# Kernel tuning notes

Measured on AMD Instinct MI355X. Metric: run time of the kernel, lower is better.

The kernel has to match this reference:

```python
"""Interleaved hybrid streaming-encoder trunk (4 layers).

Layer i uses token mixer (i mod 2): even layers a chunk-causal gMLP spatial
gating unit, odd layers chunked band attention with a learned clipped
relative-position bias. Each layer is pre-RMSNorm + residual, followed by a
pre-RMSNorm SwiGLU FFN + residual. A final RMSNorm closes the trunk.

Inputs:  x (BATCH, SEQ, D_MODEL) float32 plus per-layer parameters.
Output:  (BATCH, SEQ, D_MODEL) float32.
"""
import jax, jax.numpy as jnp
from jax import lax

D_MODEL = 1024
BATCH = 2
SEQ = 8192
DEPTH = 4

CHUNK = 64
N_MIXERS = 2
EPS = 1e-6

SGU_BLOCK = 128
GMLP_HIDDEN = 2 * D_MODEL
SGU_GROUPS = 8
SGU_GROUP_DIM = GMLP_HIDDEN // SGU_GROUPS

N_HEADS = 16
HEAD_DIM = D_MODEL // N_HEADS
LEFT_CHUNKS = 8
BAND = (LEFT_CHUNKS + 1) * CHUNK
REL_MIN = -(CHUNK - 1)
REL_MAX = 128
N_REL = REL_MAX - REL_MIN + 1

D_FF = -(-(8 * D_MODEL) // (3 * 256)) * 256

N_A = (DEPTH + 1) // 2
N_B = DEPTH // 2


def rms_norm(x, g):
    xf = x.astype(jnp.float32)
    y = xf * lax.rsqrt(jnp.mean(xf * xf, axis=-1, keepdims=True) + EPS)
    return (y * g.astype(jnp.float32)).astype(x.dtype)


def gmlp_mixer(h, w_in, v_gain, w_s, b_s, w_out):
    """u * (W_s v + b) with W_s per channel group, block-causal at CHUNK granularity."""
    bsz, seq, _ = h.shape
    uv = jax.nn.gelu(h @ w_in)
    u, v = jnp.split(uv, 2, axis=-1)
    v = rms_norm(v, v_gain)
    nb = seq // SGU_BLOCK
    v = v.reshape(bsz, nb, SGU_BLOCK, SGU_GROUPS, SGU_GROUP_DIM)
    pos = jnp.arange(SGU_BLOCK)
    mask = (pos[None, :] // CHUNK) <= (pos[:, None] // CHUNK)
    w = w_s * mask.astype(w_s.dtype)[None]
    v = jnp.einsum('gpq,bnqgc->bnpgc', w, v) + b_s.T[None, None, :, :, None]
    y = u * v.reshape(bsz, seq, GMLP_HIDDEN)
    return y @ w_out


def chunk_attention(h, w_qkv, rel_bias, w_out):
    """Each CHUNK of queries attends to its own chunk and LEFT_CHUNKS previous chunks."""
    bsz, seq, _ = h.shape
    nc = seq // CHUNK
    qkv = (h @ w_qkv).reshape(bsz, seq, 3, N_HEADS, HEAD_DIM)
    q, k, v = qkv[:, :, 0], qkv[:, :, 1], qkv[:, :, 2]
    pad = LEFT_CHUNKS * CHUNK
    kp = jnp.pad(k, ((0, 0), (pad, 0), (0, 0), (0, 0)))
    vp = jnp.pad(v, ((0, 0), (pad, 0), (0, 0), (0, 0)))
    qi = jnp.arange(CHUNK)[:, None]
    kj = jnp.arange(BAND)[None, :]
    rel_idx = jnp.clip(qi - (kj - pad), REL_MIN, REL_MAX) - REL_MIN
    bias = rel_bias[:, rel_idx].astype(jnp.float32)
    scale = HEAD_DIM ** -0.5

    def one_chunk(c):
        start = c * CHUNK
        qc = lax.dynamic_slice_in_dim(q, start, CHUNK, axis=1)
        kc = lax.dynamic_slice_in_dim(kp, start, BAND, axis=1)
        vc = lax.dynamic_slice_in_dim(vp, start, BAND, axis=1)
        s = jnp.einsum('bqhd,bkhd->bhqk', qc, kc).astype(jnp.float32) * scale + bias
        valid = kj >= pad - start
        s = jnp.where(valid[None, None], s, -jnp.inf)
        p = jax.nn.softmax(s, axis=-1).astype(vc.dtype)
        return jnp.einsum('bhqk,bkhd->bqhd', p, vc)

    o = lax.map(one_chunk, jnp.arange(nc))
    o = jnp.moveaxis(o, 0, 1).reshape(bsz, seq, N_HEADS * HEAD_DIM)
    return o @ w_out


def swiglu(h, w_gate, w_up, w_down):
    return (jax.nn.silu(h @ w_gate) * (h @ w_up)) @ w_down


def setup_inputs(seed: int = 0) -> dict:
    key = jax.random.key(seed)
    ks = jax.random.split(key, 16)
    f32 = jnp.float32

    def nrm(k, shape, scale):
        return jax.random.normal(k, shape, f32) * scale

    return {
        "x": jax.random.normal(ks[0], (BATCH, SEQ, D_MODEL), f32),
        "norm_mix_g": 1.0 + nrm(ks[1], (DEPTH, D_MODEL), 0.05),
        "norm_ffn_g": 1.0 + nrm(ks[2], (DEPTH, D_MODEL), 0.05),
        "final_g": 1.0 + nrm(ks[3], (D_MODEL,), 0.05),
        "a_w_in": nrm(ks[4], (N_A, D_MODEL, 2 * GMLP_HIDDEN), D_MODEL ** -0.5),
        "a_v_gain": 1.0 + nrm(ks[5], (N_A, GMLP_HIDDEN), 0.05),
        "a_w_s": nrm(ks[6], (N_A, SGU_GROUPS, SGU_BLOCK, SGU_BLOCK), 0.5 * SGU_BLOCK ** -0.5),
        "a_b_s": 1.0 + nrm(ks[7], (N_A, SGU_GROUPS, SGU_BLOCK), 0.1),
        "a_w_out": nrm(ks[8], (N_A, GMLP_HIDDEN, D_MODEL), GMLP_HIDDEN ** -0.5),
        "b_w_qkv": nrm(ks[9], (N_B, D_MODEL, 3 * N_HEADS * HEAD_DIM), D_MODEL ** -0.5),
        "b_rel_bias": nrm(ks[10], (N_B, N_HEADS, N_REL), 0.5),
        "b_w_out": nrm(ks[11], (N_B, N_HEADS * HEAD_DIM, D_MODEL), (N_HEADS * HEAD_DIM) ** -0.5),
        "ffn_w_gate": nrm(ks[12], (DEPTH, D_MODEL, D_FF), D_MODEL ** -0.5),
        "ffn_w_up": nrm(ks[13], (DEPTH, D_MODEL, D_FF), D_MODEL ** -0.5),
        "ffn_w_down": nrm(ks[14], (DEPTH, D_FF, D_MODEL), D_FF ** -0.5),
    }


def reference(x, norm_mix_g, norm_ffn_g, final_g, a_w_in, a_v_gain, a_w_s, a_b_s,
              a_w_out, b_w_qkv, b_rel_bias, b_w_out, ffn_w_gate, ffn_w_up, ffn_w_down):
    for i in range(DEPTH):
        j = i // N_MIXERS
        hn = rms_norm(x, norm_mix_g[i])
        if i % N_MIXERS == 0:
            x = x + gmlp_mixer(hn, a_w_in[j], a_v_gain[j], a_w_s[j], a_b_s[j], a_w_out[j])
        else:
            x = x + chunk_attention(hn, b_w_qkv[j], b_rel_bias[j], b_w_out[j])
        hn = rms_norm(x, norm_ffn_g[i])
        x = x + swiglu(hn, ffn_w_gate[i], ffn_w_up[i], ffn_w_down[i])
    return rms_norm(x, final_g)
```

## Files before the change

### kernel.hip

```cpp
#include <hip/hip_runtime.h>
#include <cstdio>
#include <cstdint>
#ifndef PROBE
#define PROBE 0
#endif
namespace pg8 {
#define PG8_LAS __attribute__((address_space(3)))
typedef unsigned short bf16_t;
typedef short bf16x8 __attribute__((ext_vector_type(8)));
typedef float f32x4 __attribute__((ext_vector_type(4)));
typedef unsigned u32x4 __attribute__((ext_vector_type(4)));
constexpr int BM = 256, BK = 64, HALF = 128, HTB = HALF * BK * 2  , STAGE_BYTES = 8 * HTB, NXCD = 8, WGM = 8;

__host__ __device__ __forceinline__ int lds_byte(int r, int c) { const int st = (r >> 4) * 2 + (c >> 5), rr = r & 15, cc = c & 31, ob = rr * 64 + cc * 2; return st * 1024 + (ob ^ (((ob >> 9) & 1) << 5)); }
__host__ __device__ __forceinline__ void stage_rc(int b, int& R, int& C) { const int st = b / 1024, sb = b % 1024, swz = sb ^ (((sb >> 9) & 1) << 5); R = (st >> 1) * 16 + swz / 64; C = (st & 1) * 32 + (swz % 64) / 2; }
__host__ __device__ __forceinline__ int perm32(int rho) { const int n = rho >> 4, i = rho & 15; return 8 * (i >> 2) + 4 * n + (i & 3); }

struct Unit { int pm, pn; };
struct Gemm { const bf16_t* A; const bf16_t* Bt; int M, N, K, lda; };

struct StaticOrder {
    int nM, nN, nwg, G, c;
    __host__ __device__ void init(int M, int N, int G_, int c_) { nM = M / BM; nN = N / BM; nwg = nM * nN; G = G_; c = c_; }
    __host__ __device__ bool next(int i, Unit& u) const {
        const long L = (long)i * G + c; if (L >= nwg) return false;
        int wgid = (int)L; { const int q = nwg / NXCD, r = nwg % NXCD, xcd = wgid % NXCD, off = wgid / NXCD; wgid = (xcd < r ? xcd * (q + 1) : r * (q + 1) + (xcd - r) * q) + off; }
        const int nig = WGM * nN, gid = wgid / nig, fm = gid * WGM, gsz = (nM - fm) < WGM ? (nM - fm) : WGM;
        u.pm = fm + ((wgid % nig) % gsz); u.pn = (wgid % nig) / gsz; return true;
    }
    __device__ __forceinline__ void a_ready(const Unit&) const {}
    __device__ __forceinline__ void done(const Unit&) const {}
};

__device__ __forceinline__ unsigned cvt_pk_bf16(float lo, float hi) { unsigned r; asm volatile("v_cvt_pk_bf16_f32 %0, %1, %2" : "=v"(r) : "v"(lo), "v"(hi)); return r; }
typedef float f32x2 __attribute__((ext_vector_type(2)));
#ifndef STORE_WT
#define STORE_WT 1
#endif
__device__ __forceinline__ void store16(void* p, u32x4 v) {
#if STORE_WT
    asm volatile("global_store_dwordx4 %0, %1, off sc1\n\ts_nop 1" :: "v"(p), "v"(v) : "memory");
#else
    *(u32x4*)p = v;
#endif
}
__device__ __forceinline__ void store16f(void* p, f32x4 v) {
#if STORE_WT
    asm volatile("global_store_dwordx4 %0, %1, off sc1\n\ts_nop 1" :: "v"(p), "v"(v) : "memory");
#else
    *(f32x4*)p = v;
#endif
}
typedef unsigned u32x2 __attribute__((ext_vector_type(2)));
__device__ __forceinline__ void store8(void* p, u32x2 v) {
#if STORE_WT
    asm volatile("global_store_dwordx2 %0, %1, off sc1\n\ts_nop 1" :: "v"(p), "v"(v) : "memory");
#else
    *(u32x2*)p = v;
#endif
}
constexpr int NSLOT_X = 16;
constexpr int NSLOT_V = 32;
__device__ __forceinline__ void row_scales(const float* ss, int row0, int fq, float inv_n, float eps, float (&rs)[2][4]) {
#pragma unroll
    for (int ai = 0; ai < 2; ++ai)
#pragma unroll
        for (int m = 0; m < 4; ++m) {
            const f32x4 v = *(const f32x4*)(ss + (size_t)(row0 + ai * HALF + m * 16) * NSLOT_X + fq * 4);
            float s = (v[0] + v[1]) + (v[2] + v[3]);
            s += __shfl_xor(s, 16); s += __shfl_xor(s, 32);
            rs[ai][m] = __builtin_amdgcn_rsqf(s * inv_n + eps);
        }
}
__device__ __forceinline__ float gelu_tanh(float x) {
    const float t = x * x, u2 = x * (2.302208198f + 0.1029432398f * t);
    const float e = __builtin_amdgcn_exp2f(-u2);
    return x * __builtin_amdgcn_rcpf(1.0f + e);
}
__device__ __forceinline__ float silu_mul(float g, float u) {
    const float e = __builtin_amdgcn_exp2f(g * -1.4426950408889634f);
    return (g * u) * __builtin_amdgcn_rcpf(1.0f + e);
}
struct EpiGeluStats {
    static constexpr bool PERM = true, AFTER_DRAIN = false, PROBE_TWICE = false;
    bf16_t* O; int ldc; const float* xss; float* vss; int vtile0; float eps;
    __device__ __forceinline__ void operator()(const f32x4 (&acc)[2][2][4][2], const Unit& u, int wr, int wc, int fr, int fq) const {
        const int row0 = u.pm * BM + wr * 64 + fr, col0 = u.pn * BM + wc * 32 + 8 * fq;
        float rs[2][4]; row_scales(xss, row0, fq, 1.0f / 1024.0f, eps, rs);
        const bool isv = u.pn >= vtile0;
#pragma unroll
        for (int ai = 0; ai < 2; ++ai)
#pragma unroll
            for (int m = 0; m < 4; ++m) { const int row = row0 + ai * HALF + m * 16; bf16_t* rowp = O + (size_t)row * ldc + col0; const float r = rs[ai][m]; float ssq = 0.f;
#pragma unroll
                for (int bj = 0; bj < 2; ++bj) { f32x4 v0 = acc[ai][bj][m][0] * r, v1 = acc[ai][bj][m][1] * r;
#pragma unroll
                    for (int e = 0; e < 4; ++e) { v0[e] = gelu_tanh(v0[e]); v1[e] = gelu_tanh(v1[e]); }
                    ssq += (v0[0] * v0[0] + v0[1] * v0[1]) + (v0[2] * v0[2] + v0[3] * v0[3]) + (v1[0] * v1[0] + v1[1] * v1[1]) + (v1[2] * v1[2] + v1[3] * v1[3]);
                    u32x4 w; w.x = cvt_pk_bf16(v0[0], v0[1]); w.y = cvt_pk_bf16(v0[2], v0[3]); w.z = cvt_pk_bf16(v1[0], v1[1]); w.w = cvt_pk_bf16(v1[2], v1[3]);
                    store16(rowp + bj * HALF, w); }
                if (isv) { ssq += __shfl_xor(ssq, 16); ssq += __shfl_xor(ssq, 32); if (fq == 0) vss[(size_t)row * NSLOT_V + (u.pn - vtile0) * 4 + wc] = ssq; } }
    }
};
struct EpiSwiglu {
    static constexpr bool PERM = true, AFTER_DRAIN = false, PROBE_TWICE = true;
    bf16_t* O; int ldc; const float* xss; float eps;
    __device__ __forceinline__ void operator()(const f32x4 (&acc)[2][2][4][2], const Unit& u, int wr, int wc, int fr, int fq) const {
        const int row0 = u.pm * BM + wr * 64 + fr, col0 = u.pn * HALF + wc * 32 + 8 * fq;
        float rs[2][4]; row_scales(xss, row0, fq, 1.0f / 1024.0f, eps, rs);
#pragma unroll
        for (int ai = 0; ai < 2; ++ai)
#pragma unroll
            for (int m = 0; m < 4; ++m) { const int row = row0 + ai * HALF + m * 16; const float r = rs[ai][m] * (PROBE == 9 ? 0.5f : 1.0f);
                const f32x4 g0 = acc[ai][0][m][0] * r, g1 = acc[ai][0][m][1] * r, u0 = acc[ai][1][m][0] * r, u1 = acc[ai][1][m][1] * r;
                float o[8];
#pragma unroll
                for (int e = 0; e < 4; ++e) { o[e] = silu_mul(g0[e], u0[e]); o[4 + e] = silu_mul(g1[e], u1[e]); }
                u32x4 w; w.x = cvt_pk_bf16(o[0], o[1]); w.y = cvt_pk_bf16(o[2], o[3]); w.z = cvt_pk_bf16(o[4], o[5]); w.w = cvt_pk_bf16(o[6], o[7]);
                store16(O + (size_t)row * ldc + col0, w); }
    }
};
struct EpiQkv {
    static constexpr bool PERM = true, AFTER_DRAIN = false, PROBE_TWICE = false;
    bf16_t* O; int ldc; size_t split_stride; const float* xss; float eps; float scale0;
    __device__ __forceinline__ void operator()(const f32x4 (&acc)[2][2][4][2], const Unit& u, int wr, int wc, int fr, int fq) const {
        const int t = u.pn >> 2; bf16_t* base = O + (size_t)t * split_stride; const float sc = (t == 0) ? scale0 : 1.0f;
        const int row0 = u.pm * BM + wr * 64 + fr, col0 = (u.pn & 3) * BM + wc * 32 + 8 * fq;
        float rs[2][4]; row_scales(xss, row0, fq, 1.0f / 1024.0f, eps, rs);
#pragma unroll
        for (int ai = 0; ai < 2; ++ai)
#pragma unroll
            for (int m = 0; m < 4; ++m) { const int row = row0 + ai * HALF + m * 16; bf16_t* rowp = base + (size_t)row * ldc + col0; const float r = rs[ai][m] * sc;
#pragma unroll
                for (int bj = 0; bj < 2; ++bj) { const f32x4 v0 = acc[ai][bj][m][0] * r, v1 = acc[ai][bj][m][1] * r;
                    u32x4 w; w.x = cvt_pk_bf16(v0[0], v0[1]); w.y = cvt_pk_bf16(v0[2], v0[3]); w.z = cvt_pk_bf16(v1[0], v1[1]); w.w = cvt_pk_bf16(v1[2], v1[3]);
                    store16(rowp + bj * HALF, w); } }
    }
};
struct EpiResid {
    static constexpr bool PERM = false, AFTER_DRAIN = false, PROBE_TWICE = false;
    const float* base; float* out; bf16_t* xb; float* xss; int ldc;
    __device__ __forceinline__ void operator()(const f32x4 (&acc)[2][2][4][2], const Unit& u, int wr, int wc, int fr, int fq) const {
        typedef unsigned u32x2v __attribute__((ext_vector_type(2)));
        asm volatile("" : "+v"(fr), "+v"(fq));
        const int row0 = u.pm * BM + wr * 64 + fr, col0 = u.pn * BM + wc * 32 + 4 * fq;
#pragma unroll
        for (int ai = 0; ai < 2; ++ai)
#pragma unroll
            for (int m = 0; m < 4; ++m) { const int row = row0 + ai * HALF + m * 16; const size_t off = (size_t)row * ldc + col0; float ssq = 0.f;
#pragma unroll
                for (int bj = 0; bj < 2; ++bj)
#pragma unroll
                    for (int n = 0; n < 2; ++n) { const f32x4 bs = *(const f32x4*)(base + off + bj * HALF + n * 16); const f32x4 o = bs + acc[ai][bj][m][n];
                        *(f32x4*)(out + off + bj * HALF + n * 16) = o; ssq += (o[0] * o[0] + o[1] * o[1]) + (o[2] * o[2] + o[3] * o[3]);
                        u32x2 w; w.x = cvt_pk_bf16(o[0], o[1]); w.y = cvt_pk_bf16(o[2], o[3]); *(u32x2*)(xb + off + bj * HALF + n * 16) = w; }
                ssq += __shfl_xor(ssq, 16); ssq += __shfl_xor(ssq, 32);
                if (fq == 0) xss[(size_t)row * NSLOT_X + u.pn * 4 + wc] = ssq;
                if (m & 1) asm volatile("" ::: "memory"); }
    }
};
template <class Epi, class Sched, bool ALIGN_EPI = false, bool SP2 = false>
__device__ __forceinline__ void gemm_phase(PG8_LAS unsigned char* lds, const Gemm g, const Sched& S, const Epi& E) {
    int tid_ = threadIdx.x; asm volatile("" : "+v"(tid_));
    const int tid = tid_, wid = __builtin_amdgcn_readfirstlane(tid >> 6), lane = tid & 63, wr = wid >> 2, wc = wid & 3, fr = lane & 15, fq = lane >> 4;
    const int K = g.K, nt = K / BK;
    unsigned voffA[2], voffB[2];
#pragma unroll
    for (int i = 0; i < 2; ++i) { int R, C; stage_rc(tid * 16 + i * 8192, R, C); const int Rb = Epi::PERM ? ((R & ~31) + perm32(R & 31)) : R;
        voffA[i] = (unsigned)(R * g.lda + C) * 2u; voffB[i] = (unsigned)(Rb * K + C) * 2u; }
    const size_t kstep = (size_t)(BK * 2);
    const size_t hstep = (size_t)HALF * K * 2;
    const size_t tstep = 2 * hstep; const size_t hstepA = (size_t)HALF * g.lda * 2, tstepA = 2 * hstepA;
    const unsigned ldsw = (unsigned)wid * 1024u;
    const int aoff = lds_byte(wr * 64 + fr, fq * 8), boff = lds_byte(wc * 32 + fr, fq * 8);
#define PG8_SA(b, h) (((b) * 2 + (h)) * HTB)
#define PG8_SB(b, h) ((4 + (b) * 2 + (h)) * HTB)
#define PG8_STAGE(bufoff, gbase, voff) do { _Pragma("unroll") for (int _i = 0; _i < 2; ++_i) \
        __builtin_amdgcn_global_load_lds((const unsigned*)((const char*)(gbase) + (voff)[_i]), (PG8_LAS unsigned*)(lds + (bufoff) + ldsw + _i * 8192), 16, 0, 0); } while (0)
#define PG8_LDA(dst, b, h) do { _Pragma("unroll") for (int m = 0; m < 4; ++m) _Pragma("unroll") for (int k = 0; k < 2; ++k) dst[m][k] = *(const PG8_LAS bf16x8*)(lds + PG8_SA(b, h) + aoff + m * 2048 + k * 1024); } while (0)
#define PG8_LDB(dst, b, h) do { _Pragma("unroll") for (int n = 0; n < 2; ++n) _Pragma("unroll") for (int k = 0; k < 2; ++k) dst[n][k] = *(const PG8_LAS bf16x8*)(lds + PG8_SB(b, h) + boff + n * 2048 + k * 1024); } while (0)
#define PG8_MMA(ai, bj, At, Bt) do { __builtin_amdgcn_s_setprio(1); _Pragma("unroll") for (int m = 0; m < 4; ++m) _Pragma("unroll") for (int n = 0; n < 2; ++n) _Pragma("unroll") for (int k = 0; k < 2; ++k) \
        acc[ai][bj][m][n] = __builtin_amdgcn_mfma_f32_16x16x32_bf16(Bt[n][k], At[m][k], acc[ai][bj][m][n], 0, 0, 0); __builtin_amdgcn_s_setprio(0); } while (0)
#define PG8_WAIT_V(n) asm volatile("s_waitcnt vmcnt(" #n ")" ::: "memory")
#define PG8_WAIT_L(n) asm volatile("s_waitcnt lgkmcnt(" #n ")" ::: "memory")
#define PG8_BAR __builtin_amdgcn_s_barrier()
#define PG8_SCHED __builtin_amdgcn_sched_barrier(0)
    Unit cur, nxt; int ui = 0;
    if (!S.next(0, cur)) return;
    f32x4 acc[2][2][4][2];
#pragma unroll
    for (int a = 0; a < 2; ++a)
#pragma unroll
        for (int b = 0; b < 2; ++b)
#pragma unroll
            for (int m = 0; m < 4; ++m)
#pragma unroll
                for (int n = 0; n < 2; ++n) acc[a][b][m][n] = (f32x4){0.f, 0.f, 0.f, 0.f};
    bf16x8 At[4][2], B0[2][2], B1[2][2];
    const char* cA = (const char*)g.A + (size_t)cur.pm * tstepA; const char* cB = (const char*)g.Bt + (size_t)cur.pn * tstep;
    S.a_ready(cur);
    if constexpr (SP2) {
        PG8_STAGE(PG8_SB(0, 0), cB, voffB); PG8_STAGE(PG8_SB(0, 1), cB + hstep, voffB); PG8_STAGE(PG8_SA(0, 0), cA, voffA); PG8_STAGE(PG8_SA(0, 1), cA + hstepA, voffA);
        if (wr == 1) PG8_BAR;
        PG8_WAIT_V(2); PG8_BAR;
        PG8_STAGE(PG8_SB(1, 0), cB + kstep, voffB); PG8_STAGE(PG8_SA(1, 0), cA + kstep, voffA); PG8_STAGE(PG8_SB(1, 1), cB + hstep + kstep, voffB);
        PG8_WAIT_V(6); PG8_BAR;
    } else {
        PG8_STAGE(PG8_SB(0, 0), cB, voffB); PG8_STAGE(PG8_SA(0, 0), cA, voffA); PG8_STAGE(PG8_SB(0, 1), cB + hstep, voffB); PG8_STAGE(PG8_SA(0, 1), cA + hstepA, voffA);
        if (wr == 1) PG8_BAR;
        PG8_WAIT_V(4); PG8_BAR;
        PG8_STAGE(PG8_SB(1, 0), cB + kstep, voffB); PG8_STAGE(PG8_SA(1, 0), cA + kstep, voffA); PG8_STAGE(PG8_SB(1, 1), cB + hstep + kstep, voffB);
        PG8_WAIT_V(6); PG8_BAR;
    }
    for (;;) {
        const bool has_next = S.next(ui + 1, nxt);
        const char* nA = has_next ? (const char*)g.A + (size_t)nxt.pm * tstepA : cA; const char* nB = has_next ? (const char*)g.Bt + (size_t)nxt.pn * tstep : cB;
        const int ntl = (PROBE == 9 && Epi::PROBE_TWICE) ? 2 * nt : nt;
        for (int t = 0; t < ntl; t += 2) {
            const bool last = (t == ntl - 2);
            const int t1 = (t + 1 >= nt) ? t + 1 - nt : t + 1, t2 = (t + 2 >= nt) ? t + 2 - nt : t + 2;
            const char* a1 = cA + (size_t)t1 * kstep;
            const char* a2 = last ? nA : cA + (size_t)t2 * kstep; const char* b2 = last ? nB : cB + (size_t)t2 * kstep;
            const char* a3 = a2 + kstep; const char* b3 = b2 + kstep;
            if (last && has_next) S.a_ready(nxt);
            if constexpr (SP2) {
            PG8_LDB(B0, 0, 0); PG8_LDB(B1, 0, 1); PG8_SCHED; PG8_LDA(At, 0, 0); PG8_STAGE(PG8_SA(1, 1), a1 + hstepA, voffA);
            PG8_WAIT_V(8); PG8_WAIT_L(0); PG8_BAR; PG8_MMA(0, 0, At, B0); PG8_MMA(0, 1, At, B1); PG8_BAR; PG8_SCHED;
            PG8_LDA(At, 0, 1); PG8_STAGE(PG8_SB(0, 0), b2, voffB); PG8_STAGE(PG8_SB(0, 1), b2 + hstep, voffB); PG8_STAGE(PG8_SA(0, 0), a2, voffA);
            PG8_WAIT_V(8); PG8_WAIT_L(0); PG8_BAR; PG8_MMA(1, 0, At, B0); PG8_MMA(1, 1, At, B1); PG8_BAR; PG8_SCHED;
            PG8_LDB(B0, 1, 0); PG8_LDB(B1, 1, 1); PG8_SCHED; PG8_LDA(At, 1, 0); PG8_STAGE(PG8_SA(0, 1), a2 + hstepA, voffA);
            PG8_WAIT_V(8); PG8_WAIT_L(0); PG8_BAR; PG8_MMA(0, 0, At, B0); PG8_MMA(0, 1, At, B1); PG8_BAR; PG8_SCHED;
            PG8_LDA(At, 1, 1); PG8_STAGE(PG8_SB(1, 0), b3, voffB); PG8_STAGE(PG8_SB(1, 1), b3 + hstep, voffB); PG8_STAGE(PG8_SA(1, 0), a3, voffA);
            PG8_WAIT_V(8); PG8_WAIT_L(0); PG8_BAR; PG8_MMA(1, 0, At, B0); PG8_MMA(1, 1, At, B1); PG8_BAR; PG8_SCHED;
            } else {
            PG8_LDB(B0, 0, 0); PG8_SCHED; PG8_LDA(At, 0, 0); PG8_STAGE(PG8_SA(1, 1), a1 + hstepA, voffA);
            PG8_WAIT_L(8); PG8_BAR; PG8_WAIT_L(0); PG8_MMA(0, 0, At, B0); PG8_BAR; PG8_SCHED;
            PG8_LDB(B1, 0, 1); PG8_STAGE(PG8_SB(0, 0), b2, voffB);
            PG8_BAR; PG8_WAIT_L(0); PG8_MMA(0, 1, At, B1); PG8_BAR;
            PG8_LDA(At, 0, 1); PG8_STAGE(PG8_SA(0, 0), a2, voffA);
            PG8_BAR; PG8_WAIT_L(0); PG8_MMA(1, 0, At, B0); PG8_BAR; PG8_SCHED;
            PG8_STAGE(PG8_SB(0, 1), b2 + hstep, voffB);
            PG8_WAIT_V(6); PG8_BAR; PG8_MMA(1, 1, At, B1); PG8_BAR;
            PG8_LDB(B0, 1, 0); PG8_SCHED; PG8_LDA(At, 1, 0); PG8_STAGE(PG8_SA(0, 1), a2 + hstepA, voffA);
            PG8_WAIT_L(8); PG8_BAR; PG8_WAIT_L(0); PG8_MMA(0, 0, At, B0); PG8_BAR; PG8_SCHED;
            PG8_LDB(B1, 1, 1); PG8_STAGE(PG8_SB(1, 0), b3, voffB);
            PG8_BAR; PG8_WAIT_L(0); PG8_MMA(0, 1, At, B1); PG8_BAR;
            PG8_LDA(At, 1, 1); PG8_STAGE(PG8_SA(1, 0), a3, voffA);
            PG8_BAR; PG8_WAIT_L(0); PG8_MMA(1, 0, At, B0); PG8_BAR; PG8_SCHED;
            PG8_STAGE(PG8_SB(1, 1), b3 + hstep, voffB);
            PG8_WAIT_V(6); PG8_BAR; PG8_MMA(1, 1, At, B1); PG8_BAR;
            }
        }
        if constexpr (ALIGN_EPI) { if (wr == 0) PG8_BAR; }
        if constexpr (!Epi::AFTER_DRAIN) { E(acc, cur, wr, wc, fr, fq); if (PROBE == 8 && Epi::PROBE_TWICE) { asm volatile("" ::: "memory"); E(acc, cur, wr, wc, fr, fq); } S.done(cur); }
        if (!has_next) break;
#pragma unroll
        for (int a = 0; a < 2; ++a)
#pragma unroll
            for (int b = 0; b < 2; ++b)
#pragma unroll
                for (int m = 0; m < 4; ++m)
#pragma unroll
                    for (int n = 0; n < 2; ++n) acc[a][b][m][n] = (f32x4){0.f, 0.f, 0.f, 0.f};
        cur = nxt; cA = nA; cB = nB; ++ui;
        if constexpr (ALIGN_EPI) { if (wr == 1) PG8_BAR; }
    }
    PG8_WAIT_V(0);
    if constexpr (!ALIGN_EPI) { if (wr == 0) PG8_BAR; }
    PG8_BAR;
    if constexpr (Epi::AFTER_DRAIN) { E.fused(acc, cur, wr, wc, fr, fq, lds, wid, lane); S.done(cur); }
#undef PG8_SA
#undef PG8_SB
#undef PG8_STAGE
#undef PG8_LDA
#undef PG8_LDB
#undef PG8_MMA
#undef PG8_WAIT_V
#undef PG8_WAIT_L
#undef PG8_BAR
#undef PG8_SCHED
}
}

constexpr int NWAVES = 8;
constexpr int BATCH = 2, SEQ = 8192, D = 1024, DEPTH = 4, M = BATCH * SEQ;
constexpr int GH = 2048, GH2 = 4096, SGU_G = 8, SGU_P = 128, SGU_C = 256;
constexpr int NH = 16, HD = 64, NREL = 192, CHUNK = 64;
constexpr int FF = 2816, FF2 = 5632;
constexpr float EPS = 1e-6f;
constexpr float LOG2E = 1.4426950408889634f;
constexpr float QSCALE = 0.125f * LOG2E;

#ifndef MK_PER_PHASE
#define MK_PER_PHASE 0
#endif
constexpr int N_PHASES = 22;

constexpr size_t MiB = 1u << 20;
constexpr size_t WS_CTL = 0, CTL_ZERO_BYTES = 64 * 1024;
constexpr size_t WS_XSS = 1 * MiB;
constexpr size_t WS_VSS = 2 * MiB;
constexpr size_t WS_W = 4 * MiB;
constexpr size_t WS_XB = 110 * MiB;
constexpr size_t WS_ACT = 142 * MiB;
constexpr size_t WS_END = 270 * MiB;
constexpr size_t WO_IN = 0, WO_AOUT = 8388608, WO_QKV = 12582912, WO_BOUT = 18874368, WO_GU = 20971520, WO_DN = 44040192, WO_END = 55574528;
static_assert(WS_W + WO_END * 2 <= WS_XB && WS_XB + (size_t)M * D * 2 <= WS_ACT && WS_ACT + (size_t)M * GH2 * 2 <= WS_END, "d_ws map");
constexpr int CW_BAR = 1024;

constexpr int RING_OFF = 0, RING_BYTES = 131072;
constexpr int LDSCTL_OFF = RING_BYTES, MISC_OFF = LDSCTL_OFF + 320;
constexpr int LDS_BYTES = 147456;
static_assert(MISC_OFF + 128 <= LDS_BYTES, "LDS map");
// ... 163 lines not shown
            for (int k = 0; k < 8; ++k) { const f32x4 v = p[k]; s += (v[0] + v[1]) + (v[2] + v[3]); }
            rsL[tid] = __builtin_amdgcn_rsqf(s * (1.0f / GH) + EPS); }
        { v4u t[8];
#pragma unroll
            for (int i = 0; i < 8; ++i) { const int pc = tid + 512 * i, q = pc >> 5, ch = pc & 31; t[i] = *(const v4u*)(uv + (size_t)(row0 + q) * GH2 + GH + g * SGU_C + ch * 8); }
#pragma unroll
            for (int i = 0; i < 8; ++i) { const int pc = tid + 512 * i, q = pc >> 5, ch = pc & 31; *(LAS v4u*)(Vimg + q * SP_V_PITCH + ch * 16) = t[i]; } }
        __syncthreads();
        { const float* ws = P.a_w_s + ((size_t)j * SGU_G + g) * SGU_P * SGU_P;
#pragma unroll
            for (int i = 0; i < 4; ++i) { const int e = tid + 512 * i, p = e >> 4, q0 = (e & 15) * 8;
                const f32x4 w0 = *(const f32x4*)(ws + p * SGU_P + q0), w1 = *(const f32x4*)(ws + p * SGU_P + q0 + 4);
                const f32x4 r0 = *(const LAS f32x4*)(rsL + q0), r1 = *(const LAS f32x4*)(rsL + q0 + 4);
                v4u o; o.x = pk2(w0[0] * r0[0], w0[1] * r0[1]); o.y = pk2(w0[2] * r0[2], w0[3] * r0[3]); o.z = pk2(w1[0] * r1[0], w1[1] * r1[1]); o.w = pk2(w1[2] * r1[2], w1[3] * r1[3]);
                *(LAS v4u*)(Aimg + p * SP_A_PITCH + q0 * 2) = o; } }
        __syncthreads();
        bf16x8 vf[2][4];
        { const LAS unsigned char* vb = Vimg + (8 * fq + ((lane & 15) >> 2)) * SP_V_PITCH + (32 * wave + 8 * (lane & 3)) * 2;
#pragma unroll
            for (int ks = 0; ks < 4; ++ks)
#pragma unroll
                for (int n = 0; n < 2; ++n) { const s16x4 lo = tr_read(vb + ks * 32 * SP_V_PITCH + n * 8), hi = tr_read(vb + ks * 32 * SP_V_PITCH + 4 * SP_V_PITCH + n * 8);
                    vf[n][ks] = (bf16x8){lo[0], lo[1], lo[2], lo[3], hi[0], hi[1], hi[2], hi[3]}; } }
        const int cc = g * SGU_C + 32 * wave + 8 * fq;
        const f32x4 gn0 = *(const f32x4*)(P.a_v_gain + (size_t)j * GH + cc), gn1 = *(const f32x4*)(P.a_v_gain + (size_t)j * GH + cc + 4);
#pragma unroll
        for (int pt = 0; pt < 8; ++pt) {
            f32x4 a0 = {0.f, 0.f, 0.f, 0.f}, a1 = {0.f, 0.f, 0.f, 0.f};
            const LAS unsigned char* ab = Aimg + (16 * pt + fr) * SP_A_PITCH + (8 * fq) * 2;
#pragma unroll
            for (int ks = 0; ks < 4; ++ks) if (ks < (pt < 4 ? 2 : 4)) { const bf16x8 af = *(const LAS bf16x8*)(ab + ks * 64);
                a0 = __builtin_amdgcn_mfma_f32_16x16x32_bf16(vf[0][ks], af, a0, 0, 0, 0); a1 = __builtin_amdgcn_mfma_f32_16x16x32_bf16(vf[1][ks], af, a1, 0, 0, 0); }
            const int p = 16 * pt + fr; bf16* up = uv + (size_t)(row0 + p) * GH2 + cc;
            const float b = P.a_b_s[((size_t)j * SGU_G + g) * SGU_P + p];
            const v4u u8 = *(const v4u*)up;
            v4u o;
            o.x = pk2(bf_lo(u8.x) * (gn0[0] * a0[0] + b), bf_hi(u8.x) * (gn0[1] * a0[1] + b)); o.y = pk2(bf_lo(u8.y) * (gn0[2] * a0[2] + b), bf_hi(u8.y) * (gn0[3] * a0[3] + b));
            o.z = pk2(bf_lo(u8.z) * (gn1[0] * a1[0] + b), bf_hi(u8.z) * (gn1[1] * a1[1] + b)); o.w = pk2(bf_lo(u8.w) * (gn1[2] * a1[2] + b), bf_hi(u8.w) * (gn1[3] * a1[3] + b));
            if (DRY) *(v4u*)(P.xb + (size_t)(row0 + p) * D + (g & 3) * SGU_C + 32 * wave + 8 * fq) = o; else pg8::store16(up, o);
        }
        __syncthreads();
    }
}

constexpr int AT_K = 0, AT_V = 16384, AT_BT = 32768, AT_WS = 33792, AT_OST = 36864;
constexpr float ATT_THR = 8.0f;
__device__ __forceinline__ int crow(int r, int hi) { return (r & 3) + 8 * (r >> 2) + 4 * hi; }
#define MX3(a, b, c) __builtin_fmaxf(__builtin_fmaxf((a), (b)), (c))
template <bool DRY> __device__ __forceinline__ void attn_phase(const Ptrs& P, int j, LAS unsigned char* lds, int vcu, int G, int tid, int wave, int lane) {
    asm volatile("" : "+v"(tid), "+v"(lane));
    bf16* Q = P.act; const bf16* Kt = P.act + (size_t)M * D; const bf16* Vt = P.act + (size_t)2 * M * D;
    const int r32 = lane & 31, hi = lane >> 5, ci = wave >> 1, qh = wave & 1;
    LAS float* bt = (LAS float*)(lds + AT_BT); LAS float* wsf = (LAS float*)(lds + AT_WS) + wave * 64;
    for (int unit = vcu; unit < BATCH * NH * (SEQ / 256); unit += G) {
        const int bh = unit >> 5, cq = unit & 31, b = bh >> 4, h = bh & 15;
        const size_t rowbase = (size_t)b * SEQ;
        if (tid < NREL) bt[tid] = P.b_rel_bias[((size_t)j * NH + h) * NREL + tid] * LOG2E;
        const size_t qrow = rowbase + (size_t)(4 * cq + ci) * CHUNK + 32 * qh;
        const int s_lo = (4 * cq >= 8) ? 0 : 8 - 4 * cq;
        const long trow0 = (long)rowbase + (long)(4 * cq - 8) * CHUNK;
        const bf16* ksrc = Kt + (trow0 + lane) * D + h * HD + wave * 8;
        const bf16* vsrc = Vt + (trow0 + 16 * (wave & 3) + (lane >> 2)) * D + h * HD + (wave >> 2) * 32 + (lane & 3) * 8;
#define ATT_DMA(t) do { const int sl_ = ((t) & 1) * 8192; \
            __builtin_amdgcn_global_load_lds((const unsigned*)(ksrc + (long)(t) * CHUNK * D), (LAS unsigned*)(lds + AT_K + sl_ + wave * 1024), 16, 0, 0); \
            __builtin_amdgcn_global_load_lds((const unsigned*)(vsrc + (long)(t) * CHUNK * D), (LAS unsigned*)(lds + AT_V + sl_ + wave * 1024), 16, 0, 0); } while (0)
        ATT_DMA(s_lo);
        bf16x8 qr[4];
#pragma unroll
        for (int d0 = 0; d0 < 4; ++d0) qr[d0] = *(const bf16x8*)(Q + (qrow + r32) * D + h * HD + d0 * 16 + hi * 8);
        float mhat = 0.f, lrun = 0.f; f32x16 o0 = {}, o1 = {};
        const int s_first = (ci > s_lo) ? ci : s_lo;
        for (int s = s_lo; s < 12; ++s) {
            asm volatile("s_waitcnt vmcnt(0)" ::: "memory");
            __syncthreads();
            if (s + 1 < 12) ATT_DMA(s + 1);
            const int delta = ci + 8 - s;
            if (delta >= 0 && delta <= 8) {
                const LAS unsigned char* Ks = lds + AT_K + (s & 1) * 8192; const LAS unsigned char* Vs = lds + AT_V + (s & 1) * 8192;
                f32x16 p0, p1;
                { const float c0 = ((delta >= 3) ? bt[NREL - 1] : 0.f) - mhat;
#pragma unroll
                    for (int r = 0; r < 16; ++r) { p0[r] = c0; p1[r] = c0; } }
                { const LAS unsigned char* kb = Ks + hi * 1024 + r32 * 16;
#pragma unroll
                    for (int d0 = 0; d0 < 4; ++d0) { const bf16x8 k0 = *(const LAS bf16x8*)(kb + d0 * 2048), k1 = *(const LAS bf16x8*)(kb + d0 * 2048 + 512);
                        p0 = __builtin_amdgcn_mfma_f32_32x32x16_bf16(k0, qr[d0], p0, 0, 0, 0); p1 = __builtin_amdgcn_mfma_f32_32x32x16_bf16(k1, qr[d0], p1, 0, 0, 0); } }
                if (delta < 3) {
                    const int base = 64 * delta + 32 * qh + r32 + 63;
#pragma unroll
                    for (int r = 0; r < 16; ++r) { const int k0 = crow(r, hi); int i0 = base - k0, i1 = base - k0 - 32; i0 = i0 > NREL - 1 ? NREL - 1 : i0; i1 = i1 > NREL - 1 ? NREL - 1 : i1; i0 = i0 < 0 ? 0 : i0; i1 = i1 < 0 ? 0 : i1;
                        p0[r] += bt[i0]; p1[r] += bt[i1]; }
                }
                float rm;
                { float a = MX3(p0[0], p0[1], p1[0]), c = MX3(p0[2], p0[3], p1[1]); a = MX3(a, p1[2], p1[3]);
#pragma unroll
                    for (int r = 4; r < 16; r += 4) { a = MX3(a, p0[r], p0[r + 1]); c = MX3(c, p0[r + 2], p0[r + 3]); a = MX3(a, p1[r], p1[r + 1]); c = MX3(c, p1[r + 2], p1[r + 3]); }
                    rm = __builtin_fmaxf(a, c);
                    auto rr = __builtin_amdgcn_permlane32_swap(__float_as_uint(rm), __float_as_uint(rm), false, false); rm = __builtin_fmaxf(__uint_as_float(rr[0]), __uint_as_float(rr[1])); }
                if (s == s_first) {
                    mhat = rm;
#pragma unroll
                    for (int r = 0; r < 16; ++r) { p0[r] -= rm; p1[r] -= rm; }
                } else if (__any(rm > ATT_THR)) {
                    const float dl = __builtin_fmaxf(rm, 0.f); mhat += dl;
#pragma unroll
                    for (int r = 0; r < 16; ++r) { p0[r] -= dl; p1[r] -= dl; }
                    const float f = __builtin_amdgcn_exp2f(-dl); lrun *= f;
                    if (hi == 0) wsf[r32] = f;
#pragma unroll
                    for (int r = 0; r < 16; ++r) { const float fr_ = wsf[crow(r, hi)]; o0[r] *= fr_; o1[r] *= fr_; }
                }
                float psum = 0.f;
#pragma unroll
                for (int r = 0; r < 16; ++r) { p0[r] = __builtin_amdgcn_exp2f(p0[r]); p1[r] = __builtin_amdgcn_exp2f(p1[r]); psum += p0[r] + p1[r]; }
                lrun += psum;
                v4u pw[4];
                pw[0] = (v4u){pk2(p0[0], p0[1]), pk2(p0[2], p0[3]), pk2(p0[4], p0[5]), pk2(p0[6], p0[7])};
                pw[1] = (v4u){pk2(p0[8], p0[9]), pk2(p0[10], p0[11]), pk2(p0[12], p0[13]), pk2(p0[14], p0[15])};
                pw[2] = (v4u){pk2(p1[0], p1[1]), pk2(p1[2], p1[3]), pk2(p1[4], p1[5]), pk2(p1[6], p1[7])};
                pw[3] = (v4u){pk2(p1[8], p1[9]), pk2(p1[10], p1[11]), pk2(p1[12], p1[13]), pk2(p1[14], p1[15])};
                const LAS unsigned char* vb = Vs + ((lane >> 4) & 1) * 32 + (lane & 3) * 8 + (4 * hi + ((lane & 15) >> 2)) * 64;
#pragma unroll
                for (int ks = 0; ks < 4; ++ks) { const bf16x8 pa = __builtin_bit_cast(bf16x8, pw[ks]);
                    { const s16x4 lo = tr_read(vb + ks * 1024), hh = tr_read(vb + ks * 1024 + 512); const bf16x8 vfr = (bf16x8){lo[0], lo[1], lo[2], lo[3], hh[0], hh[1], hh[2], hh[3]};
                        o0 = __builtin_amdgcn_mfma_f32_32x32x16_bf16(pa, vfr, o0, 0, 0, 0); }
                    { const s16x4 lo = tr_read(vb + 4096 + ks * 1024), hh = tr_read(vb + 4096 + ks * 1024 + 512); const bf16x8 vfr = (bf16x8){lo[0], lo[1], lo[2], lo[3], hh[0], hh[1], hh[2], hh[3]};
                        o1 = __builtin_amdgcn_mfma_f32_32x32x16_bf16(pa, vfr, o1, 0, 0, 0); } }
            }
        }
#undef ATT_DMA
        { auto rr = __builtin_amdgcn_permlane32_swap(__float_as_uint(lrun), __float_as_uint(lrun), false, false); lrun = __uint_as_float(rr[0]) + __uint_as_float(rr[1]); }
        if (hi == 0) wsf[32 + r32] = lrun;
        { LAS bf16* stg = (LAS bf16*)(lds + AT_OST) + wave * 2048;
#pragma unroll
            for (int r = 0; r < 16; ++r) { const int orow = crow(r, hi); const float rl = __builtin_amdgcn_rcpf(wsf[32 + orow]);
                stg[orow * 64 + r32] = (bf16)(pk2(o0[r] * rl, 0.f) & 0xffffu); stg[orow * 64 + 32 + r32] = (bf16)(pk2(o1[r] * rl, 0.f) & 0xffffu); }
            bf16* Ow = (DRY ? P.xb : Q) + qrow * D + h * HD;
#pragma unroll
            for (int i = 0; i < 4; ++i) { const int row = i * 8 + (lane >> 3), ch = lane & 7; const v4u v = *(const LAS v4u*)(stg + row * 64 + ch * 8); *(v4u*)(Ow + (size_t)row * D + ch * 8) = v; } }
        __syncthreads();
    }
}
#undef MX3

__device__ __forceinline__ void final_phase(const Ptrs& P, int vcu, int G, int wave, int lane) {
    const int gw = vcu * NWAVES + wave, NGW = G * NWAVES;
    f32x4 gn[4];
#pragma unroll
    for (int j = 0; j < 4; ++j) gn[j] = ((const f32x4*)P.final_g)[lane + 64 * j];
    for (int m = gw; m < M; m += NGW) {
        const f32x4 sv = *(const f32x4*)(P.xss + (size_t)m * pg8::NSLOT_X + (lane & 3) * 4);
        float s = (sv[0] + sv[1]) + (sv[2] + sv[3]); s += __shfl_xor(s, 1); s += __shfl_xor(s, 2);
        const float r = __builtin_amdgcn_rsqf(s * (1.0f / D) + EPS);
        GAS f32x4* xr = (GAS f32x4*)(P.out + (size_t)m * D) + lane;
#pragma unroll
        for (int j = 0; j < 4; ++j) { const f32x4 v = xr[64 * j]; xr[64 * j] = v * r * gn[j]; }
    }
}

struct Args { const float* in[15]; float* out; unsigned char* ws; int ph_lo, ph_hi; };
static_assert(sizeof(Args) == 17 * 8 + 8, "Args has no padding");
__global__ void __launch_bounds__(NWAVES * 64, 2) trunk_fwd(Args args) {
    extern __shared__ __attribute__((aligned(16))) unsigned char lds_raw[];
    LAS unsigned char* lds = (LAS unsigned char*)lds_raw;
    volatile LAS unsigned* MISC = (volatile LAS unsigned*)(lds + MISC_OFF);
    const int tid = threadIdx.x, lane = tid & 63, wave = __builtin_amdgcn_readfirstlane(tid >> 6);
    const int G = gridDim.x; const int bx = blockIdx.x; const int vcu = (G % 8 == 0) ? (bx % 8) * (G / 8) + bx / 8 : bx;
    unsigned char* ws = args.ws;
    gu32* ctl = (gu32*)(ws + WS_CTL);
    Ptrs P;
    P.x = args.in[0]; P.norm_mix_g = args.in[1]; P.norm_ffn_g = args.in[2]; P.final_g = args.in[3]; P.a_w_in = args.in[4]; P.a_v_gain = args.in[5]; P.a_w_s = args.in[6]; P.a_b_s = args.in[7];
    P.a_w_out = args.in[8]; P.b_w_qkv = args.in[9]; P.b_rel_bias = args.in[10]; P.b_w_out = args.in[11]; P.ffn_w_gate = args.in[12]; P.ffn_w_up = args.in[13]; P.ffn_w_down = args.in[14];
    P.out = args.out; P.wt = (bf16*)(ws + WS_W); P.xb = (bf16*)(ws + WS_XB); P.act = (bf16*)(ws + WS_ACT); P.xss = (float*)(ws + WS_XSS); P.vss = (float*)(ws + WS_VSS);
    for (int u = tid; u < (LDS_BYTES - LDSCTL_OFF) / 4; u += NWAVES * 64) ((LAS unsigned*)(lds + LDSCTL_OFF))[u] = 0u;
    __syncthreads();
    XcdBarrier bar; bar.bar = (unsigned*)(ctl + CW_BAR); bar.x = 0; bar.st = nullptr;
    if (!MK_PER_PHASE) bar = xcd_barrier_post((unsigned*)(ctl + CW_BAR), MISC + 8);
    const int lo = args.ph_lo, hi = args.ph_hi;
#ifndef DBG_MASK
#define DBG_MASK 0xff
#endif
#define IN(k) (lo <= (k) && (k) < hi)
#define SEAM(k) do { if (IN(k) && IN((k) + 1)) { xcd_barrier(bar); if (PROBE == 1) xcd_barrier(bar); } } while (0)

    if ((DBG_MASK & 1) && IN(0)) { p0_prologue(P, lds, vcu, G, wave, lane); if (PROBE == 2) { __syncthreads(); p0_prologue(P, lds, vcu, G, wave, lane); } }
    SEAM(0);
#pragma unroll 1
    for (int layer = 0; layer < DEPTH; ++layer) {
        const int j = layer >> 1, ph = 1 + 5 * layer;
        const bf16* wgu = P.wt + WO_GU + (size_t)layer * D * FF2; const bf16* wdn = P.wt + WO_DN + (size_t)layer * FF * D;
        if ((layer & 1) == 0) {
            if ((DBG_MASK & 2) && IN(ph)) { pg8::Gemm g{P.xb, P.wt + WO_IN + (size_t)j * D * GH2, M, GH2, D, D}; pg8::StaticOrder S; S.init(M, GH2, G, bx);
                pg8::EpiGeluStats E{P.act, GH2, P.xss, P.vss, GH / 256, EPS};
                pg8::gemm_phase<pg8::EpiGeluStats, pg8::StaticOrder, true, true>(lds + RING_OFF, g, S, E);
                if (PROBE == 5) { __syncthreads(); pg8::gemm_phase<pg8::EpiGeluStats, pg8::StaticOrder, true, true>(lds + RING_OFF, g, S, E); } }
            SEAM(ph);
            if ((DBG_MASK & 4) && IN(ph + 1)) { if (PROBE == 4) spatial_phase<true>(P, j, lds, vcu, G, tid, wave, lane); spatial_phase<false>(P, j, lds, vcu, G, tid, wave, lane); }
            SEAM(ph + 1);
            if ((DBG_MASK & 8) && IN(ph + 2)) { pg8::Gemm g{P.act, P.wt + WO_AOUT + (size_t)j * GH * D, M, D, GH, GH2}; pg8::StaticOrder S; S.init(M, D, G, bx);
                pg8::EpiResid E{layer == 0 ? P.x : P.out, P.out, P.xb, P.xss, D};
                pg8::gemm_phase<pg8::EpiResid, pg8::StaticOrder, false, true>(lds + RING_OFF, g, S, E); }
            SEAM(ph + 2);
        } else {
            if ((DBG_MASK & 16) && IN(ph)) { pg8::Gemm g{P.xb, P.wt + WO_QKV + (size_t)j * D * 3 * D, M, 3 * D, D, D}; pg8::StaticOrder S; S.init(M, 3 * D, G, bx);
                pg8::EpiQkv E{P.act, D, (size_t)M * D, P.xss, EPS, QSCALE};
                pg8::gemm_phase<pg8::EpiQkv, pg8::StaticOrder, true, true>(lds + RING_OFF, g, S, E);
                if (PROBE == 7) { __syncthreads(); pg8::gemm_phase<pg8::EpiQkv, pg8::StaticOrder, true, true>(lds + RING_OFF, g, S, E); } }
            SEAM(ph);
            if ((DBG_MASK & 32) && IN(ph + 1)) { if (PROBE == 3) attn_phase<true>(P, j, lds, vcu, G, tid, wave, lane); attn_phase<false>(P, j, lds, vcu, G, tid, wave, lane); }
            SEAM(ph + 1);
            if ((DBG_MASK & 8) && IN(ph + 2)) { pg8::Gemm g{P.act, P.wt + WO_BOUT + (size_t)j * D * D, M, D, D, D}; pg8::StaticOrder S; S.init(M, D, G, bx);
                pg8::EpiResid E{P.out, P.out, P.xb, P.xss, D};
                pg8::gemm_phase<pg8::EpiResid, pg8::StaticOrder, false, true>(lds + RING_OFF, g, S, E); }
            SEAM(ph + 2);
        }
        if ((DBG_MASK & 64) && IN(ph + 3)) { pg8::Gemm g{P.xb, wgu, M, FF2, D, D}; pg8::StaticOrder S; S.init(M, FF2, G, bx);
            pg8::EpiSwiglu E{P.act, FF, P.xss, EPS};
            pg8::gemm_phase<pg8::EpiSwiglu, pg8::StaticOrder, true, true>(lds + RING_OFF, g, S, E);
            if (PROBE == 6) { __syncthreads(); pg8::gemm_phase<pg8::EpiSwiglu, pg8::StaticOrder, true, true>(lds + RING_OFF, g, S, E); } }
        SEAM(ph + 3);
        if ((DBG_MASK & 8) && IN(ph + 4)) { pg8::Gemm g{P.act, wdn, M, D, FF, FF}; pg8::StaticOrder S; S.init(M, D, G, bx);
            pg8::EpiResid E{P.out, P.out, P.xb, P.xss, D};
            pg8::gemm_phase<pg8::EpiResid, pg8::StaticOrder, false, true>(lds + RING_OFF, g, S, E); }
        SEAM(ph + 4);
    }
    if ((DBG_MASK & 128) && IN(N_PHASES - 1)) final_phase(P, vcu, G, wave, lane);
#undef IN
#undef SEAM
}

extern "C" void kernel_launch(void* const* d_in, const int* in_sizes, int n_in, void* d_out, int out_size, void* d_ws, size_t ws_size, hipStream_t stream) {
    static int grid = 0;
    if (grid == 0) {
        if (n_in != 15 || in_sizes[0] != M * D || out_size != M * D || ws_size < WS_END) { fprintf(stderr, "kernel_launch: unexpected shapes (n_in %d, in0 %d, out %d, ws %zu < %zu); nothing launched\n", n_in, n_in > 0 ? in_sizes[0] : -1, out_size, ws_size, (size_t)WS_END); grid = -1; return; }
        int dev = 0, cus = 0, per_cu = 0;
        if (hipGetDevice(&dev) != hipSuccess || hipDeviceGetAttribute(&cus, hipDeviceAttributeMultiprocessorCount, dev) != hipSuccess) { grid = -1; return; }
        if (hipFuncSetAttribute((const void*)trunk_fwd, hipFuncAttributeMaxDynamicSharedMemorySize, LDS_BYTES) != hipSuccess) { fprintf(stderr, "kernel_launch: hipFuncSetAttribute failed\n"); grid = -1; return; }
        if (hipOccupancyMaxActiveBlocksPerMultiprocessor(&per_cu, (const void*)trunk_fwd, NWAVES * 64, LDS_BYTES) != hipSuccess || per_cu < 1) { fprintf(stderr, "kernel_launch: occupancy query reports %d workgroups per CU; nothing launched\n", per_cu); (void)hipGetLastError(); grid = -1; return; }
        grid = cus;
    }
    if (grid < 0) return;
    if (hipMemsetAsync((char*)d_ws + WS_CTL, 0, CTL_ZERO_BYTES, stream) != hipSuccess) return;
    Args a{};
    for (int i = 0; i < 15; ++i) a.in[i] = (const float*)d_in[i];
    a.out = (float*)d_out; a.ws = (unsigned char*)d_ws;
#if MK_PER_PHASE
    for (int p = 0; p < N_PHASES; ++p) { a.ph_lo = p; a.ph_hi = p + 1; hipLaunchKernelGGL(trunk_fwd, dim3(grid), dim3(NWAVES * 64), LDS_BYTES, stream, a); }
#else
    a.ph_lo = 0; a.ph_hi = N_PHASES;
    hipLaunchKernelGGL(trunk_fwd, dim3(grid), dim3(NWAVES * 64), LDS_BYTES, stream, a);
#endif
}
```

Measured before the change: 2.304 ms.

## Keep residual stream only in bf16, dropping fp32 residual copy

```diff
diff --git a/kernel.hip b/kernel.hip
--- a/kernel.hip
+++ b/kernel.hip
@@ -138,27 +138,35 @@
     }
 };
 struct EpiResid {
-    static constexpr bool PERM = false, AFTER_DRAIN = false, PROBE_TWICE = false;
-    const float* base; float* out; bf16_t* xb; float* xss; int ldc;
+    static constexpr bool PERM = true, AFTER_DRAIN = false, PROBE_TWICE = false;
+    bf16_t* xb; float* xss; int ldc;
     __device__ __forceinline__ void operator()(const f32x4 (&acc)[2][2][4][2], const Unit& u, int wr, int wc, int fr, int fq) const {
-        typedef unsigned u32x2v __attribute__((ext_vector_type(2)));
         asm volatile("" : "+v"(fr), "+v"(fq));
-        const int row0 = u.pm * BM + wr * 64 + fr, col0 = u.pn * BM + wc * 32 + 4 * fq;
+        const int row0 = u.pm * BM + wr * 64 + fr, col0 = u.pn * BM + wc * 32 + 8 * fq;
+        u32x4 pre[2][4][2];
 #pragma unroll
         for (int ai = 0; ai < 2; ++ai)
 #pragma unroll
-            for (int m = 0; m < 4; ++m) { const int row = row0 + ai * HALF + m * 16; const size_t off = (size_t)row * ldc + col0; float ssq = 0.f;
-#pragma unroll
-                for (int bj = 0; bj < 2; ++bj)
-#pragma unroll
-                    for (int n = 0; n < 2; ++n) { const f32x4 bs = *(const f32x4*)(base + off + bj * HALF + n * 16); const f32x4 o = bs + acc[ai][bj][m][n];
-                        *(f32x4*)(out + off + bj * HALF + n * 16) = o; ssq += (o[0] * o[0] + o[1] * o[1]) + (o[2] * o[2] + o[3] * o[3]);
-                        u32x2 w; w.x = cvt_pk_bf16(o[0], o[1]); w.y = cvt_pk_bf16(o[2], o[3]); *(u32x2*)(xb + off + bj * HALF + n * 16) = w; }
+            for (int m = 0; m < 4; ++m)
+#pragma unroll
+                for (int bj = 0; bj < 2; ++bj) pre[ai][m][bj] = *(const u32x4*)(xb + (size_t)(row0 + ai * HALF + m * 16) * ldc + col0 + bj * HALF);
+#pragma unroll
+        for (int ai = 0; ai < 2; ++ai)
+#pragma unroll
+            for (int m = 0; m < 4; ++m) { const int row = row0 + ai * HALF + m * 16; bf16_t* rowp = xb + (size_t)row * ldc + col0; float ssq = 0.f;
+#pragma unroll
+                for (int bj = 0; bj < 2; ++bj) { const u32x4 b = pre[ai][m][bj]; const f32x4 a0 = acc[ai][bj][m][0], a1 = acc[ai][bj][m][1];
+                    float o[8];
+                    o[0] = __uint_as_float(b.x << 16) + a0[0]; o[1] = __uint_as_float(b.x & 0xffff0000u) + a0[1]; o[2] = __uint_as_float(b.y << 16) + a0[2]; o[3] = __uint_as_float(b.y & 0xffff0000u) + a0[3];
+                    o[4] = __uint_as_float(b.z << 16) + a1[0]; o[5] = __uint_as_float(b.z & 0xffff0000u) + a1[1]; o[6] = __uint_as_float(b.w << 16) + a1[2]; o[7] = __uint_as_float(b.w & 0xffff0000u) + a1[3];
+                    ssq += ((o[0] * o[0] + o[1] * o[1]) + (o[2] * o[2] + o[3] * o[3])) + ((o[4] * o[4] + o[5] * o[5]) + (o[6] * o[6] + o[7] * o[7]));
+                    u32x4 w; w.x = cvt_pk_bf16(o[0], o[1]); w.y = cvt_pk_bf16(o[2], o[3]); w.z = cvt_pk_bf16(o[4], o[5]); w.w = cvt_pk_bf16(o[6], o[7]);
+                    store16(rowp + bj * HALF, w); }
                 ssq += __shfl_xor(ssq, 16); ssq += __shfl_xor(ssq, 32);
-                if (fq == 0) xss[(size_t)row * NSLOT_X + u.pn * 4 + wc] = ssq;
-                if (m & 1) asm volatile("" ::: "memory"); }
+                if (fq == 0) xss[(size_t)row * NSLOT_X + u.pn * 4 + wc] = ssq; }
     }
 };
+
 template <class Epi, class Sched, bool ALIGN_EPI = false, bool SP2 = false>
 __device__ __forceinline__ void gemm_phase(PG8_LAS unsigned char* lds, const Gemm g, const Sched& S, const Epi& E) {
     int tid_ = threadIdx.x; asm volatile("" : "+v"(tid_));
@@ -628,9 +636,10 @@
         const f32x4 sv = *(const f32x4*)(P.xss + (size_t)m * pg8::NSLOT_X + (lane & 3) * 4);
         float s = (sv[0] + sv[1]) + (sv[2] + sv[3]); s += __shfl_xor(s, 1); s += __shfl_xor(s, 2);
         const float r = __builtin_amdgcn_rsqf(s * (1.0f / D) + EPS);
-        GAS f32x4* xr = (GAS f32x4*)(P.out + (size_t)m * D) + lane;
-#pragma unroll
-        for (int j = 0; j < 4; ++j) { const f32x4 v = xr[64 * j]; xr[64 * j] = v * r * gn[j]; }
+        const GAS v2u* xr = (const GAS v2u*)(P.xb + (size_t)m * D) + lane;
+        GAS f32x4* orow = (GAS f32x4*)(P.out + (size_t)m * D) + lane;
+#pragma unroll
+        for (int j = 0; j < 4; ++j) { const v2u w = xr[64 * j]; const f32x4 v = {bf_lo(w.x), bf_hi(w.x), bf_lo(w.y), bf_hi(w.y)}; orow[64 * j] = v * r * gn[j]; }
     }
 }
 
@@ -674,7 +683,7 @@
             if ((DBG_MASK & 4) && IN(ph + 1)) { if (PROBE == 4) spatial_phase<true>(P, j, lds, vcu, G, tid, wave, lane); spatial_phase<false>(P, j, lds, vcu, G, tid, wave, lane); }
             SEAM(ph + 1);
             if ((DBG_MASK & 8) && IN(ph + 2)) { pg8::Gemm g{P.act, P.wt + WO_AOUT + (size_t)j * GH * D, M, D, GH, GH2}; pg8::StaticOrder S; S.init(M, D, G, bx);
-                pg8::EpiResid E{layer == 0 ? P.x : P.out, P.out, P.xb, P.xss, D};
+                pg8::EpiResid E{P.xb, P.xss, D};
                 pg8::gemm_phase<pg8::EpiResid, pg8::StaticOrder, false, true>(lds + RING_OFF, g, S, E); }
             SEAM(ph + 2);
         } else {
@@ -686,7 +695,7 @@
             if ((DBG_MASK & 32) && IN(ph + 1)) { if (PROBE == 3) attn_phase<true>(P, j, lds, vcu, G, tid, wave, lane); attn_phase<false>(P, j, lds, vcu, G, tid, wave, lane); }
             SEAM(ph + 1);
             if ((DBG_MASK & 8) && IN(ph + 2)) { pg8::Gemm g{P.act, P.wt + WO_BOUT + (size_t)j * D * D, M, D, D, D}; pg8::StaticOrder S; S.init(M, D, G, bx);
-                pg8::EpiResid E{P.out, P.out, P.xb, P.xss, D};
+                pg8::EpiResid E{P.xb, P.xss, D};
                 pg8::gemm_phase<pg8::EpiResid, pg8::StaticOrder, false, true>(lds + RING_OFF, g, S, E); }
             SEAM(ph + 2);
         }
@@ -696,7 +705,7 @@
             if (PROBE == 6) { __syncthreads(); pg8::gemm_phase<pg8::EpiSwiglu, pg8::StaticOrder, true, true>(lds + RING_OFF, g, S, E); } }
         SEAM(ph + 3);
         if ((DBG_MASK & 8) && IN(ph + 4)) { pg8::Gemm g{P.act, wdn, M, D, FF, FF}; pg8::StaticOrder S; S.init(M, D, G, bx);
-            pg8::EpiResid E{P.out, P.out, P.xb, P.xss, D};
+            pg8::EpiResid E{P.xb, P.xss, D};
             pg8::gemm_phase<pg8::EpiResid, pg8::StaticOrder, false, true>(lds + RING_OFF, g, S, E); }
         SEAM(ph + 4);
     }
```

Measured after the change: 2.062 ms. 1.12x faster.
